# Kernel optimization log

Measured on AMD Instinct MI355X. Metric: run time of the kernel, lower is better.

The kernel has to match this reference:

```python
"""One layer of a bidirectional hybrid encoder trunk (Hymba-style parallel head groups).

Per layer (macaron):
  h = x + 1/2 * SwiGLU_1(RMSNorm(x))
  u = RMSNorm(h); p = u @ W_in  (single combined input projection, columns split among head groups)
    head group A (512 ch): multi-scale centred pooling mixer (windows 2/4/8/16, pool(z) - z,
                           per-group linear map, per-channel scale)
    head group B (512 ch): bidirectional HGRN2 gated linear recurrence (4 heads, state 128x128,
                           lower-bounded forget gate, separate forget gates / lower bounds per direction,
                           chunkwise form), gated RMSNorm output
  h = h + concat(A, B) @ W_out   (single output projection)
  h = h + 1/2 * SwiGLU_2(RMSNorm(h))
final RMSNorm.

Input x: (BATCH, SEQ, D_MODEL) float32. Output: (BATCH, SEQ, D_MODEL).
"""
import jax, jax.numpy as jnp
from jax import lax

D_MODEL = 1024
BATCH = 8
SEQ = 8192
DEPTH = 1

MIX_WIDTH = D_MODEL
POOL_WIDTH = MIX_WIDTH // 2
POOL_WINDOWS = (2, 4, 8, 16)
N_POOL_GROUPS = len(POOL_WINDOWS)
POOL_GROUP = POOL_WIDTH // N_POOL_GROUPS
HGRN_WIDTH = MIX_WIDTH - POOL_WIDTH
HGRN_HEAD_DIM = 128
HGRN_HEADS = HGRN_WIDTH // HGRN_HEAD_DIM
CHUNK = 64
D_FF = 2816
EPS = 1e-6
IN_COLS = POOL_WIDTH + 5 * HGRN_WIDTH


def rmsnorm(x, w):
    xf = x.astype(jnp.float32)
    y = xf * lax.rsqrt(jnp.mean(xf * xf, axis=-1, keepdims=True) + EPS)
    return (y * w.astype(jnp.float32)).astype(x.dtype)


def swiglu(x, w_gate, w_up, w_down):
    return (jax.nn.silu(x @ w_gate) * (x @ w_up)) @ w_down


def centred_mean_minus_self(z, window):
    S = z.shape[1]
    zf = z.astype(jnp.float32)
    csum = jnp.concatenate([jnp.zeros_like(zf[:, :1]), jnp.cumsum(zf, axis=1)], axis=1)
    t = jnp.arange(S)
    lo = jnp.clip(t - window // 2, 0, S)
    hi = jnp.clip(t + window - window // 2, 0, S)
    total = jnp.take(csum, hi, axis=1) - jnp.take(csum, lo, axis=1)
    count = (hi - lo).astype(jnp.float32)[None, :, None]
    return (total / count - zf).astype(z.dtype)


def pool_mixer(z, pool_w, pool_scale):
    B, S, _ = z.shape
    zg = z.reshape(B, S, N_POOL_GROUPS, POOL_GROUP)
    pooled = jnp.stack([centred_mean_minus_self(zg[:, :, g], w) for g, w in enumerate(POOL_WINDOWS)], axis=2)
    y = jnp.einsum('bsgc,gcd->bsgd', pooled, pool_w)
    return y.reshape(B, S, POOL_WIDTH) * pool_scale


def gated_linear_recurrence(q, k, v, log_f):
    B, N, S, DK = q.shape
    DV = v.shape[-1]
    nc = S // CHUNK

    def to_chunks(a):
        return a.reshape(B, N, nc, CHUNK, a.shape[-1]).transpose(2, 0, 1, 3, 4)

    qc, kc, vc, gc = to_chunks(q), to_chunks(k), to_chunks(v), to_chunks(log_f)
    lower_tri = jnp.tril(jnp.ones((CHUNK, CHUNK), dtype=bool))

    def step(state, inp):
        q_, k_, v_, g_ = inp
        b = jnp.cumsum(g_, axis=2)
        o_inter = jnp.einsum('bnck,bnkv->bncv', q_ * jnp.exp(b), state)
        diff = b[:, :, :, None, :] - b[:, :, None, :, :]
        decay = jnp.exp(jnp.where(lower_tri[:, :, None], diff, -jnp.inf))
        scores = jnp.einsum('bnik,bnijk,bnjk->bnij', q_, decay, k_)
        o = o_inter + jnp.einsum('bnij,bnjv->bniv', scores, v_)
        b_last = b[:, :, -1:, :]
        k_dec = k_ * jnp.exp(b_last - b)
        state = state * jnp.exp(b_last[:, :, 0, :, None]) + jnp.einsum('bnck,bncv->bnkv', k_dec, v_)
        return state, o

    s0 = jnp.zeros((B, N, DK, DV), jnp.float32)
    _, o = lax.scan(step, s0, (qc, kc, vc, gc))
    return o.transpose(1, 2, 0, 3, 4).reshape(B, N, S, DV)


def hgrn2_bidirectional(q_raw, i_raw, f_fwd_raw, f_bwd_raw, g_raw, hgrn_lb, gnorm_w, layer_idx):
    B, S, _ = q_raw.shape
    N = HGRN_HEADS
    lb = jnp.cumsum(jax.nn.softmax(hgrn_lb.astype(jnp.float32), axis=1), axis=1)[:, layer_idx]

    def heads(a):
        return a.reshape(B, S, N, HGRN_HEAD_DIM).transpose(0, 2, 1, 3)

    def gate(f_raw, lb_dir):
        f = lb_dir + (1.0 - lb_dir) * jax.nn.sigmoid(f_raw.astype(jnp.float32))
        return heads(jnp.log(f)), heads(1.0 - f)

    q = heads(jax.nn.silu(q_raw.astype(jnp.float32)))
    v = heads(i_raw.astype(jnp.float32))
    logf_fwd, k_fwd = gate(f_fwd_raw, lb[0])
    logf_bwd, k_bwd = gate(f_bwd_raw, lb[1])

    def flip(a):
        return jnp.flip(a, axis=2)

    qq = jnp.concatenate([q, flip(q)], axis=1)
    kk = jnp.concatenate([k_fwd, flip(k_bwd)], axis=1)
    vv = jnp.concatenate([v, flip(v)], axis=1)
    gg = jnp.concatenate([logf_fwd, flip(logf_bwd)], axis=1)
    o = gated_linear_recurrence(qq, kk, vv, gg)
    o = o[:, :N] + flip(o[:, N:])
    o = o.transpose(0, 2, 1, 3)
    o = o * lax.rsqrt(jnp.mean(o * o, axis=-1, keepdims=True) + EPS) * gnorm_w.astype(jnp.float32)
    o = o.reshape(B, S, HGRN_WIDTH) * jax.nn.silu(g_raw.astype(jnp.float32))
    return o.astype(q_raw.dtype)


def setup_inputs(seed: int = 0) -> dict:
    key = jax.random.key(seed)
    ks = jax.random.split(key, 20)
    f32 = jnp.float32

    def nrm(k, shape, fan_in):
        return jax.random.normal(k, shape, f32) * (fan_in ** -0.5)

    def gain(k, shape):
        return 1.0 + 0.02 * jax.random.normal(k, shape, f32)

    return {
        "x": jax.random.normal(ks[0], (BATCH, SEQ, D_MODEL), f32),
        "norm_ffn1": gain(ks[1], (DEPTH, D_MODEL)),
        "w_ffn1_gate": nrm(ks[2], (DEPTH, D_MODEL, D_FF), D_MODEL),
        "w_ffn1_up": nrm(ks[3], (DEPTH, D_MODEL, D_FF), D_MODEL),
        "w_ffn1_down": nrm(ks[4], (DEPTH, D_FF, D_MODEL), D_FF),
        "norm_mix": gain(ks[5], (DEPTH, D_MODEL)),
        "w_in": nrm(ks[6], (DEPTH, D_MODEL, IN_COLS), D_MODEL),
        "pool_w": nrm(ks[7], (DEPTH, N_POOL_GROUPS, POOL_GROUP, POOL_GROUP), POOL_GROUP),
        "pool_scale": gain(ks[8], (DEPTH, POOL_WIDTH)),
        "hgrn_lb": 0.1 * jax.random.normal(ks[9], (2, DEPTH + 1, HGRN_WIDTH), f32),
        "hgrn_gnorm": gain(ks[10], (DEPTH, HGRN_HEAD_DIM)),
        "w_out": nrm(ks[11], (DEPTH, MIX_WIDTH, D_MODEL), MIX_WIDTH),
        "norm_ffn2": gain(ks[12], (DEPTH, D_MODEL)),
        "w_ffn2_gate": nrm(ks[13], (DEPTH, D_MODEL, D_FF), D_MODEL),
        "w_ffn2_up": nrm(ks[14], (DEPTH, D_MODEL, D_FF), D_MODEL),
        "w_ffn2_down": nrm(ks[15], (DEPTH, D_FF, D_MODEL), D_FF),
        "norm_final": gain(ks[16], (D_MODEL,)),
    }


def reference(x, norm_ffn1, w_ffn1_gate, w_ffn1_up, w_ffn1_down, norm_mix, w_in, pool_w, pool_scale,
              hgrn_lb, hgrn_gnorm, w_out, norm_ffn2, w_ffn2_gate, w_ffn2_up, w_ffn2_down, norm_final):
    split_at = [POOL_WIDTH + j * HGRN_WIDTH for j in range(5)]
    h = x
    for l in range(DEPTH):
        h = h + 0.5 * swiglu(rmsnorm(h, norm_ffn1[l]), w_ffn1_gate[l], w_ffn1_up[l], w_ffn1_down[l])
        u = rmsnorm(h, norm_mix[l])
        proj = u @ w_in[l]
        z_pool, q_raw, i_raw, f_fwd_raw, f_bwd_raw, g_raw = jnp.split(proj, split_at, axis=-1)
        y_pool = pool_mixer(z_pool, pool_w[l], pool_scale[l])
        y_hgrn = hgrn2_bidirectional(q_raw, i_raw, f_fwd_raw, f_bwd_raw, g_raw,
                                     hgrn_lb, hgrn_gnorm[l], l)
        h = h + jnp.concatenate([y_pool, y_hgrn], axis=-1) @ w_out[l]
        h = h + 0.5 * swiglu(rmsnorm(h, norm_ffn2[l]), w_ffn2_gate[l], w_ffn2_up[l], w_ffn2_down[l])
    return rmsnorm(h, norm_final)
```

## Files before the change

### kernel.hip

```cpp
#include <hip/hip_runtime.h>
#include <hip/hip_cooperative_groups.h>
#include <cstdio>
#include <cstdint>
namespace cg = cooperative_groups;
namespace pg8 {
#define PG8_LAS __attribute__((address_space(3)))
typedef unsigned short bf16_t;
typedef short bf16x8 __attribute__((ext_vector_type(8)));
typedef float f32x4 __attribute__((ext_vector_type(4)));
typedef unsigned u32x4 __attribute__((ext_vector_type(4)));
constexpr int BM = 256, BK = 64, HALF = 128, HTB = HALF * BK * 2  , STAGE_BYTES = 8 * HTB, NXCD = 8, WGM = 8;

__host__ __device__ __forceinline__ int lds_byte(int r, int c) { const int st = (r >> 4) * 2 + (c >> 5), rr = r & 15, cc = c & 31, ob = rr * 64 + cc * 2; return st * 1024 + (ob ^ (((ob >> 9) & 1) << 5)); }
__host__ __device__ __forceinline__ void stage_rc(int b, int& R, int& C) { const int st = b / 1024, sb = b % 1024, swz = sb ^ (((sb >> 9) & 1) << 5); R = (st >> 1) * 16 + swz / 64; C = (st & 1) * 32 + (swz % 64) / 2; }
__host__ __device__ __forceinline__ int perm32(int rho) { const int n = rho >> 4, i = rho & 15; return 8 * (i >> 2) + 4 * n + (i & 3); }

struct Unit { int pm, pn; };
struct Gemm { const bf16_t* A; const bf16_t* Bt; int M, N, K; };

struct StaticOrder {
    int nM, nN, nwg, G, c, rev;
    __host__ __device__ void init(int M, int N, int G_, int c_, int rev_ = 0) { nM = M / BM; nN = N / BM; nwg = nM * nN; G = G_; c = c_; rev = rev_; }
    __host__ __device__ bool next(int i, Unit& u) const {
        const long L = (long)i * G + c; if (L >= nwg) return false;
// ... 350 lines not shown
    constexpr int NITEMS = 4 * I_GU + 2 * I_DN + I_IN + I_OUT;
    for (int it = gw; it < NITEMS; it += NGW) {
        int r = it;
        if (r < I_GU) { transpose_item(a.in[2], FF, (bf16*)(ws + WS_WGU1), D, 0, 1, 0, a.in[1], nullptr, scr, r, lane); continue; } r -= I_GU;
        if (r < I_GU) { transpose_item(a.in[3], FF, (bf16*)(ws + WS_WGU1), D, 0, 1, 128, a.in[1], nullptr, scr, r, lane); continue; } r -= I_GU;
        if (r < I_GU) { transpose_item(a.in[13], FF, (bf16*)(ws + WS_WGU2), D, 0, 1, 0, a.in[12], nullptr, scr, r, lane); continue; } r -= I_GU;
        if (r < I_GU) { transpose_item(a.in[14], FF, (bf16*)(ws + WS_WGU2), D, 0, 1, 128, a.in[12], nullptr, scr, r, lane); continue; } r -= I_GU;
        if (r < I_DN) { transpose_item(a.in[4], D, (bf16*)(ws + WS_WD1), FF, 0, 0, 0, nullptr, nullptr, scr, r, lane); continue; } r -= I_DN;
        if (r < I_DN) { transpose_item(a.in[15], D, (bf16*)(ws + WS_WD2), FF, 0, 0, 0, nullptr, nullptr, scr, r, lane); continue; } r -= I_DN;
        if (r < I_IN) { transpose_item(a.in[6], INC, (bf16*)(ws + WS_WIN), D, 0, 0, 0, a.in[5], nullptr, scr, r, lane); continue; } r -= I_IN;
        transpose_item(a.in[11], D, (bf16*)(ws + WS_WOUT), D, 0, 0, 0, nullptr, nullptr, scr, r + (PW / 64) * (D / 32), lane);
    }
    for (int wi = gw; wi < 2048; wi += NGW) {
        const int n = (wi & 15) * 64 + lane, kq = wi >> 4, g = kq >> 5, c0 = (kq & 31) * 4;
        const float* wo = a.in[11] + (size_t)(g * 128) * D + n; const float* pw = a.in[7] + (size_t)(g * 128 + c0) * 128; const float* ps = a.in[8] + g * 128;
        f32x4 acc4 = (f32x4){0.f, 0.f, 0.f, 0.f};
#pragma unroll 8
        for (int d = 0; d < 128; d += 4) {
            const f32x4 p4 = *(const f32x4*)(ps + d);
            const f32x4 w4 = (f32x4){wo[(size_t)d * D], wo[(size_t)(d + 1) * D], wo[(size_t)(d + 2) * D], wo[(size_t)(d + 3) * D]} * p4;
#pragma unroll
            for (int e = 0; e < 4; ++e) { const f32x4 q4 = *(const f32x4*)(pw + e * 128 + d); acc4[e] += (w4[0] * q4[0] + w4[1] * q4[1]) + (w4[2] * q4[2] + w4[3] * q4[3]); } }
        *(v2u*)((bf16*)(ws + WS_WOUT) + (size_t)n * D + kq * 4) = (v2u){pk2(acc4[0], acc4[1]), pk2(acc4[2], acc4[3])};
    }
    const float* x = a.in[0]; bf16* xb = (bf16*)(ws + WS_ACTB); float* ssq = (float*)(ws + WS_SSQ);
    for (int m = gw; m < M; m += NGW) {
        const f32x4* xr = (const f32x4*)(x + (size_t)m * D) + lane; f32x4 v[4]; float s = 0.f;
#pragma unroll
        for (int j = 0; j < 4; ++j) { v[j] = __builtin_nontemporal_load(xr + 64 * j); s += (v[j].x * v[j].x + v[j].y * v[j].y) + (v[j].z * v[j].z + v[j].w * v[j].w); }
        s = wave_sum(s);
        v2u* o8 = (v2u*)(xb + (size_t)m * D) + lane;
#pragma unroll
        for (int j = 0; j < 4; ++j) o8[64 * j] = (v2u){pk2(v[j].x, v[j].y), pk2(v[j].z, v[j].w)};
        if (lane == 0) { ssq[m] = s; ssq[M + m] = 0.f; ssq[2 * M + m] = 0.f; ssq[3 * M + m] = 0.f; }
    }
    if (gw < 16) { const int i = gw * 64 + lane; const int d = i >> 9, w = i & 511; const float a0 = a.in[9][d * 1024 + w], a1 = a.in[9][d * 1024 + 512 + w];
        ((float*)(ws + WS_OMLB))[i] = 1.0f / (1.0f + expf(a0 - a1)); }
}

__device__ __forceinline__ void pool_rows(const bf16* proj, bf16* pooled, int gw, int NGW, int lane) {
    const int g = lane >> 4, half = 1 << g;
    float mul[16];
#pragma unroll
    for (int d = 0; d < 16; ++d) mul[d] = (d - 8 >= -half && d - 8 < half) ? 1.0f : 0.0f;
    for (int blk = gw; blk < M / 8; blk += NGW) {
        const int m0 = blk * 8, t0 = m0 & (SEQ - 1);
        const bf16* base = proj + (size_t)(m0 - t0) * INC + lane * 8;
        v4u z[24];
#pragma unroll
        for (int j = 0; j < 24; ++j) { const int t = t0 - 8 + j; z[j] = (t >= 0 && t < SEQ) ? __builtin_nontemporal_load((const v4u*)(base + (size_t)t * INC)) : (v4u){0u, 0u, 0u, 0u}; }
#pragma unroll
        for (int r = 0; r < 8; ++r) {
            float s[8];
#pragma unroll
            for (int e = 0; e < 8; ++e) s[e] = 0.f;
#pragma unroll
            for (int d = 0; d < 16; ++d) { const v4u w = z[r + d]; const float ml = mul[d];
                s[0] += ml * bflo(w.x); s[1] += ml * bfhi(w.x); s[2] += ml * bflo(w.y); s[3] += ml * bfhi(w.y); s[4] += ml * bflo(w.z); s[5] += ml * bfhi(w.z); s[6] += ml * bflo(w.w); s[7] += ml * bfhi(w.w); }
            const int t = t0 + r; const int lo = (t - half) < 0 ? 0 : (t - half), hi = (t + half) > SEQ ? SEQ : (t + half);
            const float inv = 1.0f / (float)(hi - lo); const v4u zc = z[r + 8];
            v4u o; o.x = pk2(s[0] * inv - bflo(zc.x), s[1] * inv - bfhi(zc.x)); o.y = pk2(s[2] * inv - bflo(zc.y), s[3] * inv - bfhi(zc.y));
            o.z = pk2(s[4] * inv - bflo(zc.z), s[5] * inv - bfhi(zc.z)); o.w = pk2(s[6] * inv - bflo(zc.w), s[7] * inv - bfhi(zc.w));
            __builtin_nontemporal_store(o, (v4u*)(pooled + (size_t)(m0 + r) * D + lane * 8));
        }
    }
}

typedef short bf16x8 __attribute__((ext_vector_type(8)));
__device__ __forceinline__ f32x4 mfma16(bf16x8 x, bf16x8 y, f32x4 c) { return __builtin_amdgcn_mfma_f32_16x16x32_bf16(x, y, c, 0, 0, 0); }
constexpr int TR_STRIDE = 144;
constexpr int CH_STRIDE = 272;

__device__ __forceinline__ float fast_ln(float x) { return __builtin_amdgcn_logf(x) * 0.69314718f; }
constexpr float ST_SCALE = 8.0f, ST_INV = 1.0f / 8.0f, ST_MAX = 440.0f;
__device__ __forceinline__ float st_clamp(float x) { return fminf(fmaxf(x, -ST_MAX), ST_MAX); }
__device__ __forceinline__ unsigned pack_fp8x4(float a, float b, float c, float d) {
    int w = 0; w = __builtin_amdgcn_cvt_pk_fp8_f32(st_clamp(a), st_clamp(b), w, false); w = __builtin_amdgcn_cvt_pk_fp8_f32(st_clamp(c), st_clamp(d), w, true); return (unsigned)w; }
__device__ __forceinline__ f32x4 unpack_fp8x4(unsigned w) { const f32x2 lo = __builtin_amdgcn_cvt_pk_f32_fp8((int)w, false), hi = __builtin_amdgcn_cvt_pk_f32_fp8((int)w, true); return (f32x4){lo.x, lo.y, hi.x, hi.y}; }

__device__ __forceinline__ void hgrn_local_item(const bf16* proj, bf16* LT, float* DV, LAS unsigned char* lds, int it, int tid) {
    const int b = it >> 9, head = (it >> 7) & 3, c = it & 127;
    const int cp = tid & 63, pg = __builtin_amdgcn_readfirstlane(tid >> 6), lane = tid & 63, fr = lane & 15, fq = lane >> 4;
    LAS unsigned char* VT = lds;
    LAS unsigned char* KF = lds + 128 * TR_STRIDE;
    LAS unsigned char* KB = lds + 2 * 128 * TR_STRIDE;
    LAS float* TF = (LAS float*)(lds + 3 * 128 * TR_STRIDE);
    LAS float* TB = TF + 1024;
    const size_t row0 = (size_t)b * SEQ + c * 64 + pg * 8;
    const bf16* pv = proj + row0 * INC + 1024 + head * 128 + 2 * cp;
    const bf16* pkf = proj + row0 * INC + 1536 + head * 128 + 2 * cp;
    const bf16* pkb = pkf + 512;
    unsigned rv[8], rkf[8], rkb[8];
#pragma unroll
    for (int i = 0; i < 8; ++i) { rv[i] = __builtin_nontemporal_load((const unsigned*)(pv + (size_t)i * INC)); rkf[i] = __builtin_nontemporal_load((const unsigned*)(pkf + (size_t)i * INC)); rkb[i] = __builtin_nontemporal_load((const unsigned*)(pkb + (size_t)i * INC)); }
    float gf[8][2], gb[8][2]; float tf0 = 0.f, tf1 = 0.f, tb0 = 0.f, tb1 = 0.f;
#pragma unroll
    for (int i = 0; i < 8; ++i) { gf[i][0] = fast_ln(1.0f - bflo(rkf[i])); gf[i][1] = fast_ln(1.0f - bfhi(rkf[i])); gb[i][0] = fast_ln(1.0f - bflo(rkb[i])); gb[i][1] = fast_ln(1.0f - bfhi(rkb[i]));
        tf0 += gf[i][0]; tf1 += gf[i][1]; tb0 += gb[i][0]; tb1 += gb[i][1]; }
    *(LAS f32x2*)(TF + pg * 128 + 2 * cp) = (f32x2){tf0, tf1}; *(LAS f32x2*)(TB + pg * 128 + 2 * cp) = (f32x2){tb0, tb1};
    { v4u w0, w1;
      w0.x = (rv[0] & 0xffffu) | (rv[1] << 16); w0.y = (rv[2] & 0xffffu) | (rv[3] << 16); w0.z = (rv[4] & 0xffffu) | (rv[5] << 16); w0.w = (rv[6] & 0xffffu) | (rv[7] << 16);
      w1.x = (rv[0] >> 16) | (rv[1] & 0xffff0000u); w1.y = (rv[2] >> 16) | (rv[3] & 0xffff0000u); w1.z = (rv[4] >> 16) | (rv[5] & 0xffff0000u); w1.w = (rv[6] >> 16) | (rv[7] & 0xffff0000u);
      *(LAS v4u*)(VT + (2 * cp) * TR_STRIDE + pg * 16) = w0; *(LAS v4u*)(VT + (2 * cp + 1) * TR_STRIDE + pg * 16) = w1; }
    __syncthreads();
    float af0 = 0.f, af1 = 0.f, bb0 = 0.f, bb1 = 0.f, sf0 = 0.f, sf1 = 0.f, sb0 = 0.f, sb1 = 0.f;
#pragma unroll
    for (int p = 0; p < 8; ++p) { const f32x2 a = *(const LAS f32x2*)(TF + p * 128 + 2 * cp), bq = *(const LAS f32x2*)(TB + p * 128 + 2 * cp);
        sf0 += a.x; sf1 += a.y; sb0 += bq.x; sb1 += bq.y; if (p > pg) { af0 += a.x; af1 += a.y; } if (p < pg) { bb0 += bq.x; bb1 += bq.y; } }
    const int seqf = (b * 4 + head) * 128 + c, seqb = ((32 + b * 4 + head)) * 128 + c;
    if (pg == 0) { *(f32x2*)(DV + (size_t)seqf * 128 + 2 * cp) = (f32x2){__expf(sf0), __expf(sf1)}; *(f32x2*)(DV + (size_t)seqb * 128 + 2 * cp) = (f32x2){__expf(sb0), __expf(sb1)}; }
    { float kd[8][2];
#pragma unroll
      for (int i = 7; i >= 0; --i) { kd[i][0] = bflo(rkf[i]) * __expf(af0); kd[i][1] = bfhi(rkf[i]) * __expf(af1); af0 += gf[i][0]; af1 += gf[i][1]; }
      v4u w0, w1; w0.x = pk2(kd[0][0], kd[1][0]); w0.y = pk2(kd[2][0], kd[3][0]); w0.z = pk2(kd[4][0], kd[5][0]); w0.w = pk2(kd[6][0], kd[7][0]);
      w1.x = pk2(kd[0][1], kd[1][1]); w1.y = pk2(kd[2][1], kd[3][1]); w1.z = pk2(kd[4][1], kd[5][1]); w1.w = pk2(kd[6][1], kd[7][1]);
      *(LAS v4u*)(KF + (2 * cp) * TR_STRIDE + pg * 16) = w0; *(LAS v4u*)(KF + (2 * cp + 1) * TR_STRIDE + pg * 16) = w1;
#pragma unroll
      for (int i = 0; i < 8; ++i) { kd[i][0] = bflo(rkb[i]) * __expf(bb0); kd[i][1] = bfhi(rkb[i]) * __expf(bb1); bb0 += gb[i][0]; bb1 += gb[i][1]; }
      w0.x = pk2(kd[0][0], kd[1][0]); w0.y = pk2(kd[2][0], kd[3][0]); w0.z = pk2(kd[4][0], kd[5][0]); w0.w = pk2(kd[6][0], kd[7][0]);
      w1.x = pk2(kd[0][1], kd[1][1]); w1.y = pk2(kd[2][1], kd[3][1]); w1.z = pk2(kd[4][1], kd[5][1]); w1.w = pk2(kd[6][1], kd[7][1]);
      *(LAS v4u*)(KB + (2 * cp) * TR_STRIDE + pg * 16) = w0; *(LAS v4u*)(KB + (2 * cp + 1) * TR_STRIDE + pg * 16) = w1; }
    __syncthreads();
    { const int dir = pg >> 2, tv0 = 2 * (pg & 3); const LAS unsigned char* KD = dir ? KB : KF;
      unsigned char* out = (unsigned char*)LT + (size_t)(dir ? seqb : seqf) * 16384;
      bf16x8 y0[2], y1[2];
#pragma unroll
      for (int ks = 0; ks < 2; ++ks) { y0[ks] = *(const LAS bf16x8*)(VT + (16 * tv0 + fr) * TR_STRIDE + (32 * ks + 8 * fq) * 2); y1[ks] = *(const LAS bf16x8*)(VT + (16 * tv0 + 16 + fr) * TR_STRIDE + (32 * ks + 8 * fq) * 2); }
#pragma unroll
      for (int tk = 0; tk < 8; ++tk) { f32x4 a0 = (f32x4){0.f, 0.f, 0.f, 0.f}, a1 = a0;
#pragma unroll
          for (int ks = 0; ks < 2; ++ks) { const bf16x8 x = *(const LAS bf16x8*)(KD + (16 * tk + fr) * TR_STRIDE + (32 * ks + 8 * fq) * 2); a0 = mfma16(x, y0[ks], a0); a1 = mfma16(x, y1[ks], a1); }
          *(unsigned*)(out + (size_t)(16 * tv0 + fr) * 128 + 16 * tk + 4 * fq) = pack_fp8x4(a0[0] * ST_SCALE, a0[1] * ST_SCALE, a0[2] * ST_SCALE, a0[3] * ST_SCALE);
          *(unsigned*)(out + (size_t)(16 * tv0 + 16 + fr) * 128 + 16 * tk + 4 * fq) = pack_fp8x4(a1[0] * ST_SCALE, a1[1] * ST_SCALE, a1[2] * ST_SCALE, a1[3] * ST_SCALE); } }
    __syncthreads();
}

__device__ __forceinline__ void hgrn_state_scan(bf16* LT, const float* DV, int T, int NT) {
    for (int x = T; x < 64 * 2048; x += NT) {
        const int seqi = x >> 11, e8 = x & 2047, dir = seqi >> 5, k0 = (e8 & 15) * 8;
        unsigned char* base = (unsigned char*)LT + (size_t)seqi * 128 * 16384 + e8 * 8; const float* dbase = DV + (size_t)seqi * 128 * 128 + k0;
        f32x4 S0 = (f32x4){0.f, 0.f, 0.f, 0.f}, S1 = S0;
        for (int cc = 0; cc < 128; cc += 8) {
            v2u L[8]; f32x4 d0[8], d1[8];
#pragma unroll
            for (int j = 0; j < 8; ++j) { const int c = dir ? (127 - cc - j) : (cc + j); L[j] = __builtin_nontemporal_load((const v2u*)(base + (size_t)c * 16384)); d0[j] = *(const f32x4*)(dbase + c * 128); d1[j] = *(const f32x4*)(dbase + c * 128 + 4); }
#pragma unroll
            for (int j = 0; j < 8; ++j) { const int c = dir ? (127 - cc - j) : (cc + j);
                *(v2u*)(base + (size_t)c * 16384) = (v2u){pack_fp8x4(S0[0], S0[1], S0[2], S0[3]), pack_fp8x4(S1[0], S1[1], S1[2], S1[3])};
                S0 = d0[j] * S0 + unpack_fp8x4(L[j].x); S1 = d1[j] * S1 + unpack_fp8x4(L[j].y); }
        }
    }
}

__device__ __forceinline__ void hgrn_out_item(const bf16* proj, const bf16* LT, const float* gnorm, bf16* ymix, LAS unsigned char* lds, int it, int tid) {
    const int b = it >> 9, head = (it >> 7) & 3, c = it & 127;
    const int cp = tid & 63, pg = __builtin_amdgcn_readfirstlane(tid >> 6), lane = tid & 63, fr = lane & 15, fq = lane >> 4;
    LAS unsigned char* QT = lds;
    LAS unsigned char* KT = lds + 64 * CH_STRIDE;
    LAS unsigned char* VT = lds + 128 * CH_STRIDE;
    LAS unsigned char* PP = VT + 128 * TR_STRIDE;
    LAS unsigned char* ST = PP + 64 * TR_STRIDE;
    LAS float* TF = (LAS float*)(ST + 128 * CH_STRIDE);
    LAS float* TB = TF + 1024;
    LAS float* RS = TB + 1024;
    const size_t row0 = (size_t)b * SEQ + c * 64 + pg * 8;
    const bf16* pq = proj + row0 * INC + 512 + head * 128 + 2 * cp;
    unsigned rq[8], rv[8], rkf[8], rkb[8];
#pragma unroll
    for (int i = 0; i < 8; ++i) { rq[i] = __builtin_nontemporal_load((const unsigned*)(pq + (size_t)i * INC)); rv[i] = __builtin_nontemporal_load((const unsigned*)(pq + (size_t)i * INC + 512)); rkf[i] = __builtin_nontemporal_load((const unsigned*)(pq + (size_t)i * INC + 1024)); rkb[i] = __builtin_nontemporal_load((const unsigned*)(pq + (size_t)i * INC + 1536)); }
    { float tf0 = 0.f, tf1 = 0.f, tb0 = 0.f, tb1 = 0.f;
#pragma unroll
      for (int i = 0; i < 8; ++i) { tf0 += fast_ln(1.0f - bflo(rkf[i])); tf1 += fast_ln(1.0f - bfhi(rkf[i])); tb0 += fast_ln(1.0f - bflo(rkb[i])); tb1 += fast_ln(1.0f - bfhi(rkb[i])); }
      *(LAS f32x2*)(TF + pg * 128 + 2 * cp) = (f32x2){tf0, tf1}; *(LAS f32x2*)(TB + pg * 128 + 2 * cp) = (f32x2){tb0, tb1};
      v4u w0, w1;
      w0.x = (rv[0] & 0xffffu) | (rv[1] << 16); w0.y = (rv[2] & 0xffffu) | (rv[3] << 16); w0.z = (rv[4] & 0xffffu) | (rv[5] << 16); w0.w = (rv[6] & 0xffffu) | (rv[7] << 16);
      w1.x = (rv[0] >> 16) | (rv[1] & 0xffff0000u); w1.y = (rv[2] >> 16) | (rv[3] & 0xffff0000u); w1.z = (rv[4] >> 16) | (rv[5] & 0xffff0000u); w1.w = (rv[6] >> 16) | (rv[7] & 0xffff0000u);
      *(LAS v4u*)(VT + (2 * cp) * TR_STRIDE + pg * 16) = w0; *(LAS v4u*)(VT + (2 * cp + 1) * TR_STRIDE + pg * 16) = w1; }
    __syncthreads();
    const int ti = pg & 3, hv = pg >> 2;
    f32x4 acc[4];
#pragma unroll
    for (int t = 0; t < 4; ++t) acc[t] = (f32x4){0.f, 0.f, 0.f, 0.f};
#pragma unroll
    for (int dir = 0; dir < 2; ++dir) {
        { const LAS float* TT = dir ? TB : TF; float o0 = 0.f, o1 = 0.f;
#pragma unroll
          for (int p = 0; p < 8; ++p) { const f32x2 a = *(const LAS f32x2*)(TT + p * 128 + 2 * cp); if (dir ? (p > pg) : (p < pg)) { o0 += a.x; o1 += a.y; } }
#pragma unroll
          for (int ii = 0; ii < 8; ++ii) { const int i = dir ? (7 - ii) : ii; const unsigned rk = dir ? rkb[i] : rkf[i];
              const float k0 = bflo(rk), k1 = bfhi(rk); o0 += fast_ln(1.0f - k0); o1 += fast_ln(1.0f - k1);
              const float e0 = __expf(o0), e1 = __expf(o1), n0 = __expf(-o0), n1 = __expf(-o1);
              *(LAS unsigned*)(QT + (8 * pg + i) * CH_STRIDE + 4 * cp) = pk2(bflo(rq[i]) * e0, bfhi(rq[i]) * e1);
              *(LAS unsigned*)(KT + (8 * pg + i) * CH_STRIDE + 4 * cp) = pk2(k0 * n0, k1 * n1); }
          const unsigned char* Sg = (const unsigned char*)LT + ((size_t)((dir * 32 + b * 4 + head) * 128 + c)) * 16384;
          v4u raw[2];
#pragma unroll
          for (int i = 0; i < 2; ++i) raw[i] = __builtin_nontemporal_load((const v4u*)(Sg + (size_t)(tid + 512 * i) * 16));
#pragma unroll
          for (int i = 0; i < 2; ++i) { const int e = tid + 512 * i; const f32x4 f0 = unpack_fp8x4(raw[i].x) * ST_INV, f1 = unpack_fp8x4(raw[i].y) * ST_INV, f2 = unpack_fp8x4(raw[i].z) * ST_INV, f3 = unpack_fp8x4(raw[i].w) * ST_INV;
              LAS v4u* dst = (LAS v4u*)(ST + (e >> 3) * CH_STRIDE + (e & 7) * 32);
              dst[0] = (v4u){pk2(f0[0], f0[1]), pk2(f0[2], f0[3]), pk2(f1[0], f1[1]), pk2(f1[2], f1[3])};
              dst[1] = (v4u){pk2(f2[0], f2[1]), pk2(f2[2], f2[3]), pk2(f3[0], f3[1]), pk2(f3[2], f3[3])}; } }
        __syncthreads();
        { bf16x8 yq[4];
#pragma unroll
          for (int ks = 0; ks < 4; ++ks) yq[ks] = *(const LAS bf16x8*)(QT + (16 * ti + fr) * CH_STRIDE + (32 * ks + 8 * fq) * 2);
#pragma unroll
          for (int jj = 0; jj < 2; ++jj) { const int tj = 2 * hv + jj; f32x4 s = (f32x4){0.f, 0.f, 0.f, 0.f};
              if (dir ? (tj >= ti) : (tj <= ti)) {
#pragma unroll
                  for (int ks = 0; ks < 4; ++ks) { const bf16x8 x = *(const LAS bf16x8*)(KT + (16 * tj + fr) * CH_STRIDE + (32 * ks + 8 * fq) * 2); s = mfma16(x, yq[ks], s); }
                  const int ipos = 16 * ti + fr, j0 = 16 * tj + 4 * fq;
#pragma unroll
                  for (int e = 0; e < 4; ++e) { const bool keep = dir ? (j0 + e >= ipos) : (j0 + e <= ipos); s[e] = keep ? s[e] : 0.f; } }
              *(LAS v2u*)(PP + (16 * ti + fr) * TR_STRIDE + (16 * tj + 4 * fq) * 2) = (v2u){pk2(s[0], s[1]), pk2(s[2], s[3])}; }
          __syncthreads();
          bf16x8 yp[2];
#pragma unroll
          for (int ks = 0; ks < 2; ++ks) yp[ks] = *(const LAS bf16x8*)(PP + (16 * ti + fr) * TR_STRIDE + (32 * ks + 8 * fq) * 2);
#pragma unroll
          for (int t = 0; t < 4; ++t) { const int tv = 4 * hv + t;
#pragma unroll
              for (int ks = 0; ks < 4; ++ks) { const bf16x8 x = *(const LAS bf16x8*)(ST + (16 * tv + fr) * CH_STRIDE + (32 * ks + 8 * fq) * 2); acc[t] = mfma16(x, yq[ks], acc[t]); }
#pragma unroll
              for (int ks = 0; ks < 2; ++ks) { const bf16x8 x = *(const LAS bf16x8*)(VT + (16 * tv + fr) * TR_STRIDE + (32 * ks + 8 * fq) * 2); acc[t] = mfma16(x, yp[ks], acc[t]); } } }
        __syncthreads();
    }
    float ss = 0.f;
#pragma unroll
    for (int t = 0; t < 4; ++t) ss += (acc[t][0] * acc[t][0] + acc[t][1] * acc[t][1]) + (acc[t][2] * acc[t][2] + acc[t][3] * acc[t][3]);
    ss += __shfl_xor(ss, 16); ss += __shfl_xor(ss, 32);
    if (fq == 0) RS[hv * 64 + 16 * ti + fr] = ss;
    __syncthreads();
    const float r = __builtin_amdgcn_rsqf((RS[16 * ti + fr] + RS[64 + 16 * ti + fr]) * (1.0f / 128.0f) + EPS);
    const size_t row = (size_t)b * SEQ + c * 64 + 16 * ti + fr;
#pragma unroll
    for (int t = 0; t < 4; ++t) { const int vcol = 64 * hv + 16 * t + 4 * fq; const f32x4 gn = *(const f32x4*)(gnorm + vcol);
        const v2u gz = __builtin_nontemporal_load((const v2u*)(proj + row * INC + 2560 + head * 128 + vcol));
        *(v2u*)(ymix + row * D + 512 + head * 128 + vcol) = (v2u){pk2(acc[t][0] * r * gn[0] * bflo(gz.x), acc[t][1] * r * gn[1] * bfhi(gz.x)), pk2(acc[t][2] * r * gn[2] * bflo(gz.y), acc[t][3] * r * gn[3] * bfhi(gz.y))}; }
}

__device__ __forceinline__ void final_norm(const bf16* hb, float* out, const float* ssq3, const float* wf, int gw, int NGW, int lane) {
    f32x4 w4[4];
#pragma unroll
    for (int j = 0; j < 2; ++j) { w4[2 * j] = *(const f32x4*)(wf + 512 * j + lane * 8); w4[2 * j + 1] = *(const f32x4*)(wf + 512 * j + lane * 8 + 4); }
    for (int m = gw; m < M; m += NGW) {
        const float r = __builtin_amdgcn_rsqf(ssq3[m] * (1.0f / 1024.0f) + EPS);
        const v4u h0 = __builtin_nontemporal_load((const v4u*)(hb + (size_t)m * D + lane * 8)), h1 = __builtin_nontemporal_load((const v4u*)(hb + (size_t)m * D + 512 + lane * 8));
        float* o = out + (size_t)m * D + lane * 8;
        __builtin_nontemporal_store((f32x4){bflo(h0.x), bfhi(h0.x), bflo(h0.y), bfhi(h0.y)} * r * w4[0], (f32x4*)(o));
        __builtin_nontemporal_store((f32x4){bflo(h0.z), bfhi(h0.z), bflo(h0.w), bfhi(h0.w)} * r * w4[1], (f32x4*)(o + 4));
        __builtin_nontemporal_store((f32x4){bflo(h1.x), bfhi(h1.x), bflo(h1.y), bfhi(h1.y)} * r * w4[2], (f32x4*)(o + 512));
        __builtin_nontemporal_store((f32x4){bflo(h1.z), bfhi(h1.z), bflo(h1.w), bfhi(h1.w)} * r * w4[3], (f32x4*)(o + 516));
    }
}

__global__ void __launch_bounds__(NWAVES * 64, 2) mk_fwd(Args args) {
    extern __shared__ __attribute__((aligned(16))) unsigned char lds_raw[];
    cg::grid_group grid = cg::this_grid();
    LAS unsigned char* lds = (LAS unsigned char*)lds_raw;
    const int tid = threadIdx.x, lane = tid & 63, wave = __builtin_amdgcn_readfirstlane(tid >> 6);
    const int G = gridDim.x, bx = blockIdx.x;
    const int vcu = (G % 8 == 0) ? (bx % 8) * (G / 8) + bx / 8 : bx;
    const int gw = vcu * NWAVES + wave, NGW = G * NWAVES;
    unsigned char* ws = args.ws;
    float* ssq = (float*)(ws + WS_SSQ);
    bf16* actb = (bf16*)(ws + WS_ACTB); bf16* ymix = (bf16*)(ws + WS_YMIX); bf16* proj = (bf16*)(ws + WS_PROJ); bf16* hid = (bf16*)(ws + WS_PROJ);
    bf16* LT = (bf16*)(ws + WS_LT); float* DV = args.out; bf16* pooled = (bf16*)(ws + WS_POOLED);

    volatile LAS unsigned* MISC = (volatile LAS unsigned*)(lds + 131072 + 320);
    if (tid < 32) MISC[tid] = 0u;
    __syncthreads();
    const XcdBarrier bar = xcd_barrier_post((unsigned*)(ws + WS_BAR), MISC + 8);
    p0_prologue(args, lds, gw, NGW, wave, lane);
    if (args.ws == nullptr) grid.sync();
    xcd_barrier(bar);
#define FFN_UP(h, WGU, SSQIN) { pg8::Gemm g{actb + (size_t)(h) * MH * D, (const bf16*)(ws + (WGU)), MH, 2 * FF, D}; pg8::StaticOrder S; S.init(MH, 2 * FF, G, bx); \
      pg8::EpiSwiglu E{hid + (size_t)(h) * MH * FF, FF, (SSQIN) + (h) * MH}; pg8::gemm_phase<pg8::EpiSwiglu, pg8::StaticOrder, true, true>(lds, g, S, E); }
#define FFN_DOWN(h, WD, SSQOUT) { pg8::Gemm g{hid + (size_t)(h) * MH * FF, (const bf16*)(ws + (WD)), MH, D, FF}; pg8::StaticOrder S; S.init(MH, D, G, bx, 1); \
      pg8::EpiResid E{actb + (size_t)(h) * MH * D, (SSQOUT) + (h) * MH, 0.5f, D}; pg8::gemm_phase<pg8::EpiResid, pg8::StaticOrder, true, true>(lds, g, S, E); }
    constexpr int MH = M / 2;
    FFN_UP(0, WS_WGU1, ssq)
    xcd_barrier(bar);
    FFN_DOWN(0, WS_WD1, ssq + M)
    FFN_UP(1, WS_WGU1, ssq)
    xcd_barrier(bar);
    FFN_DOWN(1, WS_WD1, ssq + M)
    xcd_barrier(bar);
    { pg8::Gemm g{actb, (const bf16*)(ws + WS_WIN), M, INC, D}; pg8::StaticOrder S; S.init(M, INC, G, bx);
      pg8::EpiProj E{proj, INC, ssq + M, (const float*)(ws + WS_OMLB)};
      pg8::gemm_phase<pg8::EpiProj, pg8::StaticOrder, true, true>(lds, g, S, E); }
    xcd_barrier(bar);
    pool_rows(proj, ymix, gw, NGW, lane);
    for (int it = bx; it < 4096; it += G) hgrn_local_item(proj, LT, DV, lds, it, tid);
    xcd_barrier(bar);
    hgrn_state_scan(LT, DV, bx * (NWAVES * 64) + tid, G * NWAVES * 64);
    xcd_barrier(bar);
    for (int it = bx; it < 4096; it += G) hgrn_out_item(proj, LT, args.in[10], ymix, lds, it, tid);
    xcd_barrier(bar);
    { pg8::Gemm g{ymix, (const bf16*)(ws + WS_WOUT), M, D, D}; pg8::StaticOrder S; S.init(M, D, G, bx);
      pg8::EpiResid E{actb, ssq + 2 * M, 1.0f, D};
      pg8::gemm_phase<pg8::EpiResid, pg8::StaticOrder, true, true>(lds, g, S, E); }
    xcd_barrier(bar);
    FFN_UP(0, WS_WGU2, ssq + 2 * M)
    xcd_barrier(bar);
    FFN_DOWN(0, WS_WD2, ssq + 3 * M)
    FFN_UP(1, WS_WGU2, ssq + 2 * M)
    xcd_barrier(bar);
    FFN_DOWN(1, WS_WD2, ssq + 3 * M)
    xcd_barrier(bar);
#undef FFN_UP
#undef FFN_DOWN
    final_norm(actb, args.out, ssq + 3 * M, args.in[16], gw, NGW, lane);
}

extern "C" void kernel_launch(void* const* d_in, const int* in_sizes, int n_in, void* d_out, int out_size, void* d_ws, size_t ws_size, hipStream_t stream) {
    static int grid = 0;
    if (grid == 0) {
        if (n_in != 17 || in_sizes[0] != M * D || out_size != M * D || ws_size < WS_END) { fprintf(stderr, "kernel_launch: unexpected shapes: n_in %d in0 %d out %d ws %zu\n", n_in, n_in > 0 ? in_sizes[0] : -1, out_size, ws_size); grid = -1; return; }
        int dev = 0, cus = 0, per_cu = 0;
        if (hipGetDevice(&dev) != hipSuccess || hipDeviceGetAttribute(&cus, hipDeviceAttributeMultiprocessorCount, dev) != hipSuccess) { grid = -1; return; }
        if (hipFuncSetAttribute((const void*)mk_fwd, hipFuncAttributeMaxDynamicSharedMemorySize, LDS_BYTES) != hipSuccess) { fprintf(stderr, "kernel_launch: hipFuncSetAttribute failed\n"); grid = -1; return; }
        if (hipOccupancyMaxActiveBlocksPerMultiprocessor(&per_cu, (const void*)mk_fwd, NWAVES * 64, LDS_BYTES) != hipSuccess || per_cu < 1) { fprintf(stderr, "kernel_launch: occupancy query says %d\n", per_cu); per_cu = 1; }
        (void)hipGetLastError();
        grid = cus * 1;
    }
    if (grid < 0) return;
    if (hipMemsetAsync((char*)d_ws + WS_BAR, 0, 16384, stream) != hipSuccess) { fprintf(stderr, "kernel_launch: memset of barrier words failed\n"); return; }
    Args a{};
    for (int i = 0; i < 17; ++i) a.in[i] = (const float*)d_in[i];
    a.out = (float*)d_out; a.ws = (unsigned char*)d_ws;
    void* kargs[] = {&a};
    hipError_t e = hipLaunchCooperativeKernel((const void*)mk_fwd, dim3(grid), dim3(NWAVES * 64), kargs, LDS_BYTES, stream);
    if (e != hipSuccess) fprintf(stderr, "kernel_launch: cooperative launch failed: %s (grid %d)\n", hipGetErrorString(e), grid);
}
```

Measured before the change: 3.118 ms.

## Fuse both HGRN output directions, prefetch next item, run FFN GEMMs unsplit

The HGRN output stage now builds both directions' Q/K tiles at once. It keeps the fp8 chunk states in LDS and converts them to bf16 fragments on the fly, which cuts the per-direction barriers and the separate dequantize pass. The next work item's projection loads and the gate loads are issued early, so global latency overlaps with compute. The FFN up/down GEMMs run over the full M instead of two half-M passes, removing barriers and enlarging each tile schedule. In exchange it uses more LDS and registers, which may lower occupancy, and it needs the full-size hidden buffer in the workspace.

```diff
diff --git a/kernel.hip b/kernel.hip
--- a/kernel.hip
+++ b/kernel.hip
@@ -526,80 +526,97 @@
     }
 }
 
-__device__ __forceinline__ void hgrn_out_item(const bf16* proj, const bf16* LT, const float* gnorm, bf16* ymix, LAS unsigned char* lds, int it, int tid) {
+__device__ __forceinline__ bf16x8 frag_fp8(const LAS unsigned char* p) {
+    const v2u w = *(const LAS v2u*)p; const f32x4 a = unpack_fp8x4(w.x), c = unpack_fp8x4(w.y);
+    return __builtin_bit_cast(bf16x8, (v4u){pk2(a[0], a[1]), pk2(a[2], a[3]), pk2(c[0], c[1]), pk2(c[2], c[3])});
+}
+struct HoP { unsigned rq[8], rv[8], rkf[8], rkb[8]; };
+__device__ __forceinline__ void hgrn_out_loadp(const bf16* proj, int it, int tid, HoP& P) {
+    const int b = it >> 9, head = (it >> 7) & 3, c = it & 127, cp = tid & 63, pg = __builtin_amdgcn_readfirstlane(tid >> 6);
+    const bf16* pq = proj + ((size_t)b * SEQ + c * 64 + pg * 8) * INC + 512 + head * 128 + 2 * cp;
+#pragma unroll
+    for (int i = 0; i < 8; ++i) { P.rq[i] = __builtin_nontemporal_load((const unsigned*)(pq + (size_t)i * INC)); P.rv[i] = __builtin_nontemporal_load((const unsigned*)(pq + (size_t)i * INC + 512));
+        P.rkf[i] = __builtin_nontemporal_load((const unsigned*)(pq + (size_t)i * INC + 1024)); P.rkb[i] = __builtin_nontemporal_load((const unsigned*)(pq + (size_t)i * INC + 1536)); }
+}
+__device__ __forceinline__ void hgrn_out_item(const bf16* proj, const bf16* LT, const float* gnorm, bf16* ymix, LAS unsigned char* lds, int it, int tid, const HoP& R, int it_next, HoP& NX) {
     const int b = it >> 9, head = (it >> 7) & 3, c = it & 127;
     const int cp = tid & 63, pg = __builtin_amdgcn_readfirstlane(tid >> 6), lane = tid & 63, fr = lane & 15, fq = lane >> 4;
-    LAS unsigned char* QT = lds;
-    LAS unsigned char* KT = lds + 64 * CH_STRIDE;
-    LAS unsigned char* VT = lds + 128 * CH_STRIDE;
+    LAS unsigned char* QTB = lds;
+    LAS unsigned char* KTB = lds + 64 * CH_STRIDE;
+    LAS unsigned char* VT = lds + 256 * CH_STRIDE;
     LAS unsigned char* PP = VT + 128 * TR_STRIDE;
-    LAS unsigned char* ST = PP + 64 * TR_STRIDE;
-    LAS float* TF = (LAS float*)(ST + 128 * CH_STRIDE);
+    LAS unsigned char* S8 = PP + 64 * TR_STRIDE;
+    LAS float* TF = (LAS float*)(S8 + 2 * 128 * TR_STRIDE);
     LAS float* TB = TF + 1024;
     LAS float* RS = TB + 1024;
-    const size_t row0 = (size_t)b * SEQ + c * 64 + pg * 8;
-    const bf16* pq = proj + row0 * INC + 512 + head * 128 + 2 * cp;
-    unsigned rq[8], rv[8], rkf[8], rkb[8];
-#pragma unroll
-    for (int i = 0; i < 8; ++i) { rq[i] = __builtin_nontemporal_load((const unsigned*)(pq + (size_t)i * INC)); rv[i] = __builtin_nontemporal_load((const unsigned*)(pq + (size_t)i * INC + 512)); rkf[i] = __builtin_nontemporal_load((const unsigned*)(pq + (size_t)i * INC + 1024)); rkb[i] = __builtin_nontemporal_load((const unsigned*)(pq + (size_t)i * INC + 1536)); }
+    const int ti = pg & 3, hv = pg >> 2;
+    v4u rawS[2][2];
+#pragma unroll
+    for (int dd = 0; dd < 2; ++dd) { const unsigned char* Sg = (const unsigned char*)LT + ((size_t)((dd * 32 + b * 4 + head) * 128 + c)) * 16384;
+#pragma unroll
+        for (int i = 0; i < 2; ++i) rawS[dd][i] = __builtin_nontemporal_load((const v4u*)(Sg + (size_t)(tid + 512 * i) * 16)); }
+    v2u gzr[4];
+    { const size_t rowg = (size_t)b * SEQ + c * 64 + 16 * ti + fr;
+#pragma unroll
+      for (int t = 0; t < 4; ++t) gzr[t] = __builtin_nontemporal_load((const v2u*)(proj + rowg * INC + 2560 + head * 128 + 64 * hv + 16 * t + 4 * fq)); }
     { float tf0 = 0.f, tf1 = 0.f, tb0 = 0.f, tb1 = 0.f;
 #pragma unroll
-      for (int i = 0; i < 8; ++i) { tf0 += fast_ln(1.0f - bflo(rkf[i])); tf1 += fast_ln(1.0f - bfhi(rkf[i])); tb0 += fast_ln(1.0f - bflo(rkb[i])); tb1 += fast_ln(1.0f - bfhi(rkb[i])); }
+      for (int i = 0; i < 8; ++i) { tf0 += fast_ln(1.0f - bflo(R.rkf[i])); tf1 += fast_ln(1.0f - bfhi(R.rkf[i])); tb0 += fast_ln(1.0f - bflo(R.rkb[i])); tb1 += fast_ln(1.0f - bfhi(R.rkb[i])); }
       *(LAS f32x2*)(TF + pg * 128 + 2 * cp) = (f32x2){tf0, tf1}; *(LAS f32x2*)(TB + pg * 128 + 2 * cp) = (f32x2){tb0, tb1};
       v4u w0, w1;
-      w0.x = (rv[0] & 0xffffu) | (rv[1] << 16); w0.y = (rv[2] & 0xffffu) | (rv[3] << 16); w0.z = (rv[4] & 0xffffu) | (rv[5] << 16); w0.w = (rv[6] & 0xffffu) | (rv[7] << 16);
-      w1.x = (rv[0] >> 16) | (rv[1] & 0xffff0000u); w1.y = (rv[2] >> 16) | (rv[3] & 0xffff0000u); w1.z = (rv[4] >> 16) | (rv[5] & 0xffff0000u); w1.w = (rv[6] >> 16) | (rv[7] & 0xffff0000u);
+      w0.x = (R.rv[0] & 0xffffu) | (R.rv[1] << 16); w0.y = (R.rv[2] & 0xffffu) | (R.rv[3] << 16); w0.z = (R.rv[4] & 0xffffu) | (R.rv[5] << 16); w0.w = (R.rv[6] & 0xffffu) | (R.rv[7] << 16);
+      w1.x = (R.rv[0] >> 16) | (R.rv[1] & 0xffff0000u); w1.y = (R.rv[2] >> 16) | (R.rv[3] & 0xffff0000u); w1.z = (R.rv[4] >> 16) | (R.rv[5] & 0xffff0000u); w1.w = (R.rv[6] >> 16) | (R.rv[7] & 0xffff0000u);
       *(LAS v4u*)(VT + (2 * cp) * TR_STRIDE + pg * 16) = w0; *(LAS v4u*)(VT + (2 * cp + 1) * TR_STRIDE + pg * 16) = w1; }
     __syncthreads();
-    const int ti = pg & 3, hv = pg >> 2;
-    f32x4 acc[4];
-#pragma unroll
-    for (int t = 0; t < 4; ++t) acc[t] = (f32x4){0.f, 0.f, 0.f, 0.f};
+    if (it_next < 4096) hgrn_out_loadp(proj, it_next, tid, NX);
 #pragma unroll
     for (int dir = 0; dir < 2; ++dir) {
-        { const LAS float* TT = dir ? TB : TF; float o0 = 0.f, o1 = 0.f;
-#pragma unroll
-          for (int p = 0; p < 8; ++p) { const f32x2 a = *(const LAS f32x2*)(TT + p * 128 + 2 * cp); if (dir ? (p > pg) : (p < pg)) { o0 += a.x; o1 += a.y; } }
-#pragma unroll
-          for (int ii = 0; ii < 8; ++ii) { const int i = dir ? (7 - ii) : ii; const unsigned rk = dir ? rkb[i] : rkf[i];
-              const float k0 = bflo(rk), k1 = bfhi(rk); o0 += fast_ln(1.0f - k0); o1 += fast_ln(1.0f - k1);
-              const float e0 = __expf(o0), e1 = __expf(o1), n0 = __expf(-o0), n1 = __expf(-o1);
-              *(LAS unsigned*)(QT + (8 * pg + i) * CH_STRIDE + 4 * cp) = pk2(bflo(rq[i]) * e0, bfhi(rq[i]) * e1);
-              *(LAS unsigned*)(KT + (8 * pg + i) * CH_STRIDE + 4 * cp) = pk2(k0 * n0, k1 * n1); }
-          const unsigned char* Sg = (const unsigned char*)LT + ((size_t)((dir * 32 + b * 4 + head) * 128 + c)) * 16384;
-          v4u raw[2];
-#pragma unroll
-          for (int i = 0; i < 2; ++i) raw[i] = __builtin_nontemporal_load((const v4u*)(Sg + (size_t)(tid + 512 * i) * 16));
-#pragma unroll
-          for (int i = 0; i < 2; ++i) { const int e = tid + 512 * i; const f32x4 f0 = unpack_fp8x4(raw[i].x) * ST_INV, f1 = unpack_fp8x4(raw[i].y) * ST_INV, f2 = unpack_fp8x4(raw[i].z) * ST_INV, f3 = unpack_fp8x4(raw[i].w) * ST_INV;
-              LAS v4u* dst = (LAS v4u*)(ST + (e >> 3) * CH_STRIDE + (e & 7) * 32);
-              dst[0] = (v4u){pk2(f0[0], f0[1]), pk2(f0[2], f0[3]), pk2(f1[0], f1[1]), pk2(f1[2], f1[3])};
-              dst[1] = (v4u){pk2(f2[0], f2[1]), pk2(f2[2], f2[3]), pk2(f3[0], f3[1]), pk2(f3[2], f3[3])}; } }
-        __syncthreads();
-        { bf16x8 yq[4];
-#pragma unroll
-          for (int ks = 0; ks < 4; ++ks) yq[ks] = *(const LAS bf16x8*)(QT + (16 * ti + fr) * CH_STRIDE + (32 * ks + 8 * fq) * 2);
-#pragma unroll
-          for (int jj = 0; jj < 2; ++jj) { const int tj = 2 * hv + jj; f32x4 s = (f32x4){0.f, 0.f, 0.f, 0.f};
-              if (dir ? (tj >= ti) : (tj <= ti)) {
-#pragma unroll
-                  for (int ks = 0; ks < 4; ++ks) { const bf16x8 x = *(const LAS bf16x8*)(KT + (16 * tj + fr) * CH_STRIDE + (32 * ks + 8 * fq) * 2); s = mfma16(x, yq[ks], s); }
-                  const int ipos = 16 * ti + fr, j0 = 16 * tj + 4 * fq;
-#pragma unroll
-                  for (int e = 0; e < 4; ++e) { const bool keep = dir ? (j0 + e >= ipos) : (j0 + e <= ipos); s[e] = keep ? s[e] : 0.f; } }
-              *(LAS v2u*)(PP + (16 * ti + fr) * TR_STRIDE + (16 * tj + 4 * fq) * 2) = (v2u){pk2(s[0], s[1]), pk2(s[2], s[3])}; }
-          __syncthreads();
-          bf16x8 yp[2];
-#pragma unroll
-          for (int ks = 0; ks < 2; ++ks) yp[ks] = *(const LAS bf16x8*)(PP + (16 * ti + fr) * TR_STRIDE + (32 * ks + 8 * fq) * 2);
-#pragma unroll
-          for (int t = 0; t < 4; ++t) { const int tv = 4 * hv + t;
-#pragma unroll
-              for (int ks = 0; ks < 4; ++ks) { const bf16x8 x = *(const LAS bf16x8*)(ST + (16 * tv + fr) * CH_STRIDE + (32 * ks + 8 * fq) * 2); acc[t] = mfma16(x, yq[ks], acc[t]); }
-#pragma unroll
-              for (int ks = 0; ks < 2; ++ks) { const bf16x8 x = *(const LAS bf16x8*)(VT + (16 * tv + fr) * TR_STRIDE + (32 * ks + 8 * fq) * 2); acc[t] = mfma16(x, yp[ks], acc[t]); } } }
-        __syncthreads();
-    }
+        const LAS float* TT = dir ? TB : TF; float o0 = 0.f, o1 = 0.f;
+        LAS unsigned char* QT = QTB + dir * 128 * CH_STRIDE; LAS unsigned char* KT = KTB + dir * 128 * CH_STRIDE;
+#pragma unroll
+        for (int p = 0; p < 8; ++p) { const f32x2 a = *(const LAS f32x2*)(TT + p * 128 + 2 * cp); if (dir ? (p > pg) : (p < pg)) { o0 += a.x; o1 += a.y; } }
+#pragma unroll
+        for (int ii = 0; ii < 8; ++ii) { const int i = dir ? (7 - ii) : ii; const unsigned rk = dir ? R.rkb[i] : R.rkf[i];
+            const float k0 = bflo(rk), k1 = bfhi(rk); o0 += fast_ln(1.0f - k0); o1 += fast_ln(1.0f - k1);
+            const float e0 = __expf(o0), e1 = __expf(o1), n0 = __expf(-o0), n1 = __expf(-o1);
+            *(LAS unsigned*)(QT + (8 * pg + i) * CH_STRIDE + 4 * cp) = pk2(bflo(R.rq[i]) * e0, bfhi(R.rq[i]) * e1);
+            *(LAS unsigned*)(KT + (8 * pg + i) * CH_STRIDE + 4 * cp) = pk2(k0 * n0, k1 * n1); }
+    }
+#pragma unroll
+    for (int dd = 0; dd < 2; ++dd)
+#pragma unroll
+        for (int i = 0; i < 2; ++i) { const int e = tid + 512 * i; *(LAS v4u*)(S8 + dd * 128 * TR_STRIDE + (e >> 3) * TR_STRIDE + (e & 7) * 16) = rawS[dd][i]; }
+    __syncthreads();
+    bf16x8 yq[2][4];
+#pragma unroll
+    for (int dir = 0; dir < 2; ++dir)
+#pragma unroll
+        for (int ks = 0; ks < 4; ++ks) yq[dir][ks] = *(const LAS bf16x8*)(QTB + dir * 128 * CH_STRIDE + (16 * ti + fr) * CH_STRIDE + (32 * ks + 8 * fq) * 2);
+#pragma unroll
+    for (int jj = 0; jj < 2; ++jj) { const int tj = 2 * hv + jj; f32x4 st = (f32x4){0.f, 0.f, 0.f, 0.f};
+        const int ipos = 16 * ti + fr, j0 = 16 * tj + 4 * fq;
+#pragma unroll
+        for (int dir = 0; dir < 2; ++dir) {
+            if (dir ? (tj >= ti) : (tj <= ti)) { f32x4 sd = (f32x4){0.f, 0.f, 0.f, 0.f};
+#pragma unroll
+                for (int ks = 0; ks < 4; ++ks) { const bf16x8 x = *(const LAS bf16x8*)(KTB + dir * 128 * CH_STRIDE + (16 * tj + fr) * CH_STRIDE + (32 * ks + 8 * fq) * 2); sd = mfma16(x, yq[dir][ks], sd); }
+#pragma unroll
+                for (int e = 0; e < 4; ++e) { const bool keep = dir ? (j0 + e >= ipos) : (j0 + e <= ipos); st[e] += keep ? sd[e] : 0.f; } } }
+        *(LAS v2u*)(PP + (16 * ti + fr) * TR_STRIDE + (16 * tj + 4 * fq) * 2) = (v2u){pk2(st[0], st[1]), pk2(st[2], st[3])}; }
+    __syncthreads();
+    f32x4 acc[4], acci[4];
+    { bf16x8 yp[2];
+#pragma unroll
+      for (int ks = 0; ks < 2; ++ks) yp[ks] = *(const LAS bf16x8*)(PP + (16 * ti + fr) * TR_STRIDE + (32 * ks + 8 * fq) * 2);
+#pragma unroll
+      for (int t = 0; t < 4; ++t) { const int tv = 4 * hv + t; acc[t] = (f32x4){0.f, 0.f, 0.f, 0.f}; acci[t] = acc[t];
+#pragma unroll
+          for (int ks = 0; ks < 2; ++ks) { const bf16x8 x = *(const LAS bf16x8*)(VT + (16 * tv + fr) * TR_STRIDE + (32 * ks + 8 * fq) * 2); acc[t] = mfma16(x, yp[ks], acc[t]); }
+#pragma unroll
+          for (int dir = 0; dir < 2; ++dir)
+#pragma unroll
+              for (int ks = 0; ks < 4; ++ks) { const bf16x8 x = frag_fp8(S8 + dir * 128 * TR_STRIDE + (16 * tv + fr) * TR_STRIDE + 32 * ks + 8 * fq); acci[t] = mfma16(x, yq[dir][ks], acci[t]); }
+          acc[t] = acc[t] + acci[t] * ST_INV; } }
     float ss = 0.f;
 #pragma unroll
     for (int t = 0; t < 4; ++t) ss += (acc[t][0] * acc[t][0] + acc[t][1] * acc[t][1]) + (acc[t][2] * acc[t][2] + acc[t][3] * acc[t][3]);
@@ -610,7 +627,7 @@
     const size_t row = (size_t)b * SEQ + c * 64 + 16 * ti + fr;
 #pragma unroll
     for (int t = 0; t < 4; ++t) { const int vcol = 64 * hv + 16 * t + 4 * fq; const f32x4 gn = *(const f32x4*)(gnorm + vcol);
-        const v2u gz = __builtin_nontemporal_load((const v2u*)(proj + row * INC + 2560 + head * 128 + vcol));
+        const v2u gz = gzr[t];
         *(v2u*)(ymix + row * D + 512 + head * 128 + vcol) = (v2u){pk2(acc[t][0] * r * gn[0] * bflo(gz.x), acc[t][1] * r * gn[1] * bfhi(gz.x)), pk2(acc[t][2] * r * gn[2] * bflo(gz.y), acc[t][3] * r * gn[3] * bfhi(gz.y))}; }
 }
 
@@ -642,24 +659,20 @@
     bf16* actb = (bf16*)(ws + WS_ACTB); bf16* ymix = (bf16*)(ws + WS_YMIX); bf16* proj = (bf16*)(ws + WS_PROJ); bf16* hid = (bf16*)(ws + WS_PROJ);
     bf16* LT = (bf16*)(ws + WS_LT); float* DV = args.out; bf16* pooled = (bf16*)(ws + WS_POOLED);
 
-    volatile LAS unsigned* MISC = (volatile LAS unsigned*)(lds + 131072 + 320);
+    volatile LAS unsigned* MISC = (volatile LAS unsigned*)(lds + 143360);
     if (tid < 32) MISC[tid] = 0u;
     __syncthreads();
     const XcdBarrier bar = xcd_barrier_post((unsigned*)(ws + WS_BAR), MISC + 8);
     p0_prologue(args, lds, gw, NGW, wave, lane);
     if (args.ws == nullptr) grid.sync();
     xcd_barrier(bar);
-#define FFN_UP(h, WGU, SSQIN) { pg8::Gemm g{actb + (size_t)(h) * MH * D, (const bf16*)(ws + (WGU)), MH, 2 * FF, D}; pg8::StaticOrder S; S.init(MH, 2 * FF, G, bx); \
-      pg8::EpiSwiglu E{hid + (size_t)(h) * MH * FF, FF, (SSQIN) + (h) * MH}; pg8::gemm_phase<pg8::EpiSwiglu, pg8::StaticOrder, true, true>(lds, g, S, E); }
-#define FFN_DOWN(h, WD, SSQOUT) { pg8::Gemm g{hid + (size_t)(h) * MH * FF, (const bf16*)(ws + (WD)), MH, D, FF}; pg8::StaticOrder S; S.init(MH, D, G, bx, 1); \
-      pg8::EpiResid E{actb + (size_t)(h) * MH * D, (SSQOUT) + (h) * MH, 0.5f, D}; pg8::gemm_phase<pg8::EpiResid, pg8::StaticOrder, true, true>(lds, g, S, E); }
-    constexpr int MH = M / 2;
-    FFN_UP(0, WS_WGU1, ssq)
-    xcd_barrier(bar);
-    FFN_DOWN(0, WS_WD1, ssq + M)
-    FFN_UP(1, WS_WGU1, ssq)
-    xcd_barrier(bar);
-    FFN_DOWN(1, WS_WD1, ssq + M)
+    { pg8::Gemm g{actb, (const bf16*)(ws + WS_WGU1), M, 2 * FF, D}; pg8::StaticOrder S; S.init(M, 2 * FF, G, bx);
+      pg8::EpiSwiglu E{hid, FF, ssq};
+      pg8::gemm_phase<pg8::EpiSwiglu, pg8::StaticOrder, true, true>(lds, g, S, E); }
+    xcd_barrier(bar);
+    { pg8::Gemm g{hid, (const bf16*)(ws + WS_WD1), M, D, FF}; pg8::StaticOrder S; S.init(M, D, G, bx, 1);
+      pg8::EpiResid E{actb, ssq + M, 0.5f, D};
+      pg8::gemm_phase<pg8::EpiResid, pg8::StaticOrder, true, true>(lds, g, S, E); }
     xcd_barrier(bar);
     { pg8::Gemm g{actb, (const bf16*)(ws + WS_WIN), M, INC, D}; pg8::StaticOrder S; S.init(M, INC, G, bx);
       pg8::EpiProj E{proj, INC, ssq + M, (const float*)(ws + WS_OMLB)};
@@ -670,21 +683,24 @@
     xcd_barrier(bar);
     hgrn_state_scan(LT, DV, bx * (NWAVES * 64) + tid, G * NWAVES * 64);
     xcd_barrier(bar);
-    for (int it = bx; it < 4096; it += G) hgrn_out_item(proj, LT, args.in[10], ymix, lds, it, tid);
+    { HoP PA, PB; int it = bx;
+      if (it < 4096) hgrn_out_loadp(proj, it, tid, PA);
+      for (; it < 4096; it += 2 * G) {
+          hgrn_out_item(proj, LT, args.in[10], ymix, lds, it, tid, PA, it + G, PB);
+          if (it + G < 4096) hgrn_out_item(proj, LT, args.in[10], ymix, lds, it + G, tid, PB, it + 2 * G, PA); } }
     xcd_barrier(bar);
     { pg8::Gemm g{ymix, (const bf16*)(ws + WS_WOUT), M, D, D}; pg8::StaticOrder S; S.init(M, D, G, bx);
       pg8::EpiResid E{actb, ssq + 2 * M, 1.0f, D};
       pg8::gemm_phase<pg8::EpiResid, pg8::StaticOrder, true, true>(lds, g, S, E); }
     xcd_barrier(bar);
-    FFN_UP(0, WS_WGU2, ssq + 2 * M)
-    xcd_barrier(bar);
-    FFN_DOWN(0, WS_WD2, ssq + 3 * M)
-    FFN_UP(1, WS_WGU2, ssq + 2 * M)
-    xcd_barrier(bar);
-    FFN_DOWN(1, WS_WD2, ssq + 3 * M)
-    xcd_barrier(bar);
-#undef FFN_UP
-#undef FFN_DOWN
+    { pg8::Gemm g{actb, (const bf16*)(ws + WS_WGU2), M, 2 * FF, D}; pg8::StaticOrder S; S.init(M, 2 * FF, G, bx);
+      pg8::EpiSwiglu E{hid, FF, ssq + 2 * M};
+      pg8::gemm_phase<pg8::EpiSwiglu, pg8::StaticOrder, true, true>(lds, g, S, E); }
+    xcd_barrier(bar);
+    { pg8::Gemm g{hid, (const bf16*)(ws + WS_WD2), M, D, FF}; pg8::StaticOrder S; S.init(M, D, G, bx, 1);
+      pg8::EpiResid E{actb, ssq + 3 * M, 0.5f, D};
+      pg8::gemm_phase<pg8::EpiResid, pg8::StaticOrder, true, true>(lds, g, S, E); }
+    xcd_barrier(bar);
     final_norm(actb, args.out, ssq + 3 * M, args.in[16], gw, NGW, lane);
 }
 
```

Result: no change. 3.106 ms (-0.4%).
